# Kernel optimization log

Hardware: AMD Instinct MI355X
Metric: run time of the kernel (lower is better)

## Reference

```python
"""Two-layer interleaved hybrid decoder trunk (causal).

Layer i uses token mixer (i mod 2): 0 -> multi-scale retention (chunkwise recurrent form),
1 -> forgetting attention (softmax attention with cumulative log-forget-gate bias).
Every layer: macaron half-step SwiGLU, token mixer, macaron half-step SwiGLU, then a
Gemma-3n style gated per-layer input embedding. Pre-RMSNorm everywhere, one final RMSNorm.

Inputs:
  x            (BATCH, SEQ, D_MODEL)
  p            (DEPTH, BATCH, SEQ, D_PLE)
  norm_w       (DEPTH, 4, D_MODEL)           gains: ffn1, mixer, ffn2, per-layer-input gate
  ffn_w_in     (DEPTH, 2, D_MODEL, 2*D_FF)   [gate | up] for the two half FFNs
  ffn_w_out    (DEPTH, 2, D_FF, D_MODEL)
  ret_w_in     (N_RET, D_MODEL, RET_IN)      [q | k | v | g]
  ret_gn_w     (N_RET, RET_HEADS, RET_DV)
  ret_w_out    (N_RET, RET_HEADS*RET_DV, D_MODEL)
  fox_w_in     (N_FOX, D_MODEL, FOX_IN)      [q | k | v | forget logits]
  fox_b_f      (N_FOX, FOX_HEADS)
  fox_w_out    (N_FOX, D_MODEL, D_MODEL)
  ple_w_proj   (DEPTH, D_PLE, D_MODEL)
  ple_w_gate   (DEPTH, D_MODEL, D_MODEL)
  final_norm_w (D_MODEL,)
Output: (BATCH, SEQ, D_MODEL)
"""
import jax, jax.numpy as jnp
from jax import lax

D_MODEL = 1024
BATCH = 8
SEQ = 4096
DEPTH = 2

N_MIXERS = 2
N_RET = (DEPTH + 1) // 2
N_FOX = DEPTH // 2
D_PLE = 256
D_FF = 2816
EPS = 1e-6
RET_DK = 256
RET_HEADS = D_MODEL // RET_DK
RET_DV = 2 * RET_DK
RET_CHUNK = 128
ROPE_BASE = 10000.0
RET_IN = RET_HEADS * (2 * RET_DK + 2 * RET_DV)
FOX_DH = 64
FOX_HEADS = D_MODEL // FOX_DH
FOX_BLOCK = 128
FOX_IN = 3 * FOX_HEADS * FOX_DH + FOX_HEADS


def rmsnorm(x, w):
    xf = x.astype(jnp.float32)
    y = xf * lax.rsqrt(jnp.mean(xf * xf, axis=-1, keepdims=True) + EPS)
    return (y * w.astype(jnp.float32)).astype(x.dtype)


def swiglu(x, w_in, w_out):
    g, u = jnp.split(x @ w_in, 2, axis=-1)
    return (jax.nn.silu(g) * u) @ w_out


def rotary(x, pos):
    half = x.shape[-1] // 2
    inv_freq = ROPE_BASE ** (-jnp.arange(half, dtype=jnp.float32) / half)
    ang = pos[:, None] * inv_freq[None, :]
    cos = jnp.cos(ang)[None, :, None, :]
    sin = jnp.sin(ang)[None, :, None, :]
    xf = x.astype(jnp.float32)
    x1, x2 = xf[..., :half], xf[..., half:]
    return jnp.concatenate([x1 * cos - x2 * sin, x1 * sin + x2 * cos], axis=-1).astype(x.dtype)


def retention(h, w_in, gn_w, w_out):
    B, S, _ = h.shape
    H, DK, DV, C = RET_HEADS, RET_DK, RET_DV, RET_CHUNK
    NC = S // C
    q, k, v, g = jnp.split(h @ w_in, [H * DK, 2 * H * DK, 2 * H * DK + H * DV], axis=-1)
    pos = jnp.arange(S, dtype=jnp.float32)
    q = rotary(q.reshape(B, S, H, DK), pos)
    k = rotary(k.reshape(B, S, H, DK), pos) * (DK ** -0.5)
    v = v.reshape(B, S, H, DV)
    log_gamma = jnp.log1p(-jnp.exp2(-5.0 - jnp.arange(H, dtype=jnp.float32)))
    idx = jnp.arange(C, dtype=jnp.float32)
    diff = idx[:, None] - idx[None, :]
    decay_intra = jnp.where(diff[None] >= 0,
                            jnp.exp(log_gamma[:, None, None] * jnp.maximum(diff, 0.0)[None]), 0.0)
    zeta = jnp.exp(log_gamma[:, None] * (C - 1 - idx)[None, :])
    xi = jnp.exp(log_gamma[:, None] * (idx + 1)[None, :]).T
    gamma_c = jnp.exp(log_gamma * C)

    def to_chunks(t):
        return t.reshape(B, NC, C, H, t.shape[-1]).transpose(1, 0, 2, 3, 4)

    def step(state, inp):
        qc, kc, vc = inp
        qf, kf, vf = (t.astype(jnp.float32) for t in (qc, kc, vc))
        s = jnp.einsum('bqhd,bkhd->bhqk', qf, kf) * decay_intra[None]
        inner = jnp.einsum('bhqk,bkhe->bqhe', s, vf)
        cross = jnp.einsum('bqhd,bhde->bqhe', qf, state) * xi[None, :, :, None]
        new_state = gamma_c[None, :, None, None] * state + jnp.einsum('bkhd,hk,bkhe->bhde', kf, zeta, vf)
        return new_state, (inner + cross).astype(qc.dtype)

    state0 = jnp.zeros((B, H, DK, DV), jnp.float32)
    _, o = lax.scan(step, state0, (to_chunks(q), to_chunks(k), to_chunks(v)))
    o = o.transpose(1, 0, 2, 3, 4).reshape(B, S, H, DV)
    o = rmsnorm(o, gn_w)
    y = jax.nn.silu(g) * o.reshape(B, S, H * DV)
    return y @ w_out


def forgetting_attention(h, w_in, b_f, w_out):
    B, S, D = h.shape
    H, DH, Q = FOX_HEADS, FOX_DH, FOX_BLOCK
    NB = S // Q
    q, k, v, fz = jnp.split(h @ w_in, [H * DH, 2 * H * DH, 3 * H * DH], axis=-1)
    q = q.reshape(B, S, H, DH).transpose(0, 2, 1, 3)
    k = k.reshape(B, S, H, DH).transpose(0, 2, 1, 3)
    v = v.reshape(B, S, H, DH).transpose(0, 2, 1, 3)
    log_f = jax.nn.log_sigmoid(fz.astype(jnp.float32) + b_f.astype(jnp.float32))
    c = jnp.cumsum(log_f, axis=1).transpose(0, 2, 1)
    kpos = jnp.arange(S)
    scale = DH ** -0.5

    def block(i):
        start = i * Q
        qb = lax.dynamic_slice_in_dim(q, start, Q, axis=2)
        cb = lax.dynamic_slice_in_dim(c, start, Q, axis=2)
        logits = (jnp.einsum('bhqd,bhkd->bhqk', qb, k).astype(jnp.float32) * scale
                  + cb[..., None] - c[:, :, None, :])
        qpos = start + jnp.arange(Q)
        logits = jnp.where((kpos[None, :] <= qpos[:, None])[None, None], logits, -jnp.inf)
        w = jax.nn.softmax(logits, axis=-1)
        return jnp.einsum('bhqk,bhkd->bhqd', w.astype(v.dtype), v)

    o = lax.map(block, jnp.arange(NB))
    o = o.transpose(1, 0, 3, 2, 4).reshape(B, S, H * DH)
    return o @ w_out


def setup_inputs(seed: int = 0) -> dict:
    key = jax.random.key(seed)
    ks = jax.random.split(key, 14)
    f32 = jnp.float32
    nrm = lambda k, shape, fan: jax.random.normal(k, shape, f32) * (fan ** -0.5)
    return {
        "x": jax.random.normal(ks[0], (BATCH, SEQ, D_MODEL), f32),
        "p": jax.random.normal(ks[1], (DEPTH, BATCH, SEQ, D_PLE), f32),
        "norm_w": 1.0 + 0.02 * jax.random.normal(ks[2], (DEPTH, 4, D_MODEL), f32),
        "ffn_w_in": nrm(ks[3], (DEPTH, 2, D_MODEL, 2 * D_FF), D_MODEL),
        "ffn_w_out": nrm(ks[4], (DEPTH, 2, D_FF, D_MODEL), D_FF),
        "ret_w_in": nrm(ks[5], (N_RET, D_MODEL, RET_IN), D_MODEL),
        "ret_gn_w": 1.0 + 0.02 * jax.random.normal(ks[6], (N_RET, RET_HEADS, RET_DV), f32),
        "ret_w_out": nrm(ks[7], (N_RET, RET_HEADS * RET_DV, D_MODEL), RET_HEADS * RET_DV),
        "fox_w_in": nrm(ks[8], (N_FOX, D_MODEL, FOX_IN), D_MODEL),
        "fox_b_f": jax.random.uniform(ks[9], (N_FOX, FOX_HEADS), f32, 1.0, 4.0),
        "fox_w_out": nrm(ks[10], (N_FOX, D_MODEL, D_MODEL), D_MODEL),
        "ple_w_proj": nrm(ks[11], (DEPTH, D_PLE, D_MODEL), D_PLE),
        "ple_w_gate": nrm(ks[12], (DEPTH, D_MODEL, D_MODEL), D_MODEL),
        "final_norm_w": 1.0 + 0.02 * jax.random.normal(ks[13], (D_MODEL,), f32),
    }


def reference(x, p, norm_w, ffn_w_in, ffn_w_out, ret_w_in, ret_gn_w, ret_w_out,
              fox_w_in, fox_b_f, fox_w_out, ple_w_proj, ple_w_gate, final_norm_w):
    h = x
    for i in range(DEPTH):
        nw = norm_w[i]
        h = h + 0.5 * swiglu(rmsnorm(h, nw[0]), ffn_w_in[i, 0], ffn_w_out[i, 0])
        hn = rmsnorm(h, nw[1])
        j = i // N_MIXERS
        if i % N_MIXERS == 0:
            h = h + retention(hn, ret_w_in[j], ret_gn_w[j], ret_w_out[j])
        else:
            h = h + forgetting_attention(hn, fox_w_in[j], fox_b_f[j], fox_w_out[j])
        h = h + 0.5 * swiglu(rmsnorm(h, nw[2]), ffn_w_in[i, 1], ffn_w_out[i, 1])
        gate = jax.nn.sigmoid(rmsnorm(h, nw[3]) @ ple_w_gate[i])
        h = h + gate * (p[i] @ ple_w_proj[i])
    return rmsnorm(h, final_norm_w)
```

## Files before the change

### kernel.hip

```cpp
#include <hip/hip_runtime.h>
#include <hip/hip_cooperative_groups.h>
#include <cstdio>
#include <cstdint>
namespace cg = cooperative_groups;
namespace pg8 {
#define PG8_LAS __attribute__((address_space(3)))
typedef unsigned short bf16_t;
typedef short bf16x8 __attribute__((ext_vector_type(8)));
typedef float f32x4 __attribute__((ext_vector_type(4)));
typedef unsigned u32x4 __attribute__((ext_vector_type(4)));
constexpr int BM = 256, BK = 64, HALF = 128, HTB = HALF * BK * 2  , STAGE_BYTES = 8 * HTB, NXCD = 8, WGM = 8;

__host__ __device__ __forceinline__ int lds_byte(int r, int c) { const int st = (r >> 4) * 2 + (c >> 5), rr = r & 15, cc = c & 31, ob = rr * 64 + cc * 2; return st * 1024 + (ob ^ (((ob >> 9) & 1) << 5)); }
__host__ __device__ __forceinline__ void stage_rc(int b, int& R, int& C) { const int st = b / 1024, sb = b % 1024, swz = sb ^ (((sb >> 9) & 1) << 5); R = (st >> 1) * 16 + swz / 64; C = (st & 1) * 32 + (swz % 64) / 2; }
__host__ __device__ __forceinline__ int perm32(int rho) { const int n = rho >> 4, i = rho & 15; return 8 * (i >> 2) + 4 * n + (i & 3); }

struct Unit { int pm, pn; };
struct Gemm { const bf16_t* A; const bf16_t* Bt; int M, N, K; };

struct StaticOrder {
    int nM, nN, nwg, G, c;
    __host__ __device__ void init(int M, int N, int G_, int c_) { nM = M / BM; nN = N / BM; nwg = nM * nN; G = G_; c = c_; }
    __host__ __device__ bool next(int i, Unit& u) const {
        const long L = (long)i * G + c; if (L >= nwg) return false;
        int wgid = (int)L; { const int q = nwg / NXCD, r = nwg % NXCD, xcd = wgid % NXCD, off = wgid / NXCD; wgid = (xcd < r ? xcd * (q + 1) : r * (q + 1) + (xcd - r) * q) + off; }
        const int nig = WGM * nN, gid = wgid / nig, fm = gid * WGM, gsz = (nM - fm) < WGM ? (nM - fm) : WGM;
        u.pm = fm + ((wgid % nig) % gsz); u.pn = (wgid % nig) / gsz; return true;
    }
    __device__ __forceinline__ void a_ready(const Unit&) const {}
    __device__ __forceinline__ void done(const Unit&) const {}
};
__device__ __forceinline__ unsigned cvt_pk_bf16(float lo, float hi) { unsigned r; asm volatile("v_cvt_pk_bf16_f32 %0, %1, %2" : "=v"(r) : "v"(lo), "v"(hi)); return r; }
__device__ __forceinline__ u32x4 pack8(const f32x4 v0, const f32x4 v1) { u32x4 w; w.x = cvt_pk_bf16(v0[0], v0[1]); w.y = cvt_pk_bf16(v0[2], v0[3]); w.z = cvt_pk_bf16(v1[0], v1[1]); w.w = cvt_pk_bf16(v1[2], v1[3]); return w; }
__device__ __forceinline__ float bflo(unsigned u) { return __uint_as_float(u << 16); }
__device__ __forceinline__ float bfhi(unsigned u) { return __uint_as_float(u & 0xffff0000u); }
__device__ __forceinline__ void unpack8(const u32x4 w, f32x4& v0, f32x4& v1) { v0 = (f32x4){bflo(w.x), bfhi(w.x), bflo(w.y), bfhi(w.y)}; v1 = (f32x4){bflo(w.z), bfhi(w.z), bflo(w.w), bfhi(w.w)}; }
__device__ __forceinline__ float sigm(float x) { return __builtin_amdgcn_rcpf(1.0f + __builtin_amdgcn_exp2f(-1.4426950408889634f * x)); }
__device__ __forceinline__ f32x4 silu4(const f32x4 x) { return (f32x4){x[0] * sigm(x[0]), x[1] * sigm(x[1]), x[2] * sigm(x[2]), x[3] * sigm(x[3])}; }
__device__ __forceinline__ f32x4 sigm4(const f32x4 x) { return (f32x4){sigm(x[0]), sigm(x[1]), sigm(x[2]), sigm(x[3])}; }
__device__ __forceinline__ float rinv_of(const float* ss, int r) { return 1.0f / sqrtf(ss[r] * (1.0f / 1024.0f) + 1e-6f); }
#define EPI_ARGS const f32x4 (&acc)[2][2][4][2], const Unit& u, int wr, int wc, int fr, int fq
#define EPI_ROWS(ai, m) (u.pm * BM + (ai) * HALF + wr * 64 + (m) * 16 + fr)

struct EpiSwiglu { static constexpr bool PERM = true, AFTER_DRAIN = false; bf16_t* act; const float* ss;
    __device__ __forceinline__ void operator()(EPI_ARGS) const {
        const int col0 = u.pn * HALF + wc * 32 + 8 * fq;
#pragma unroll
        for (int ai = 0; ai < 2; ++ai)
#pragma unroll
            for (int m = 0; m < 4; ++m) { const int r = EPI_ROWS(ai, m); const float ri = rinv_of(ss, r);
                const f32x4 a0 = silu4(acc[ai][0][m][0] * ri) * (acc[ai][1][m][0] * ri), a1 = silu4(acc[ai][0][m][1] * ri) * (acc[ai][1][m][1] * ri);
                *(u32x4*)(act + (size_t)r * 2816 + col0) = pack8(a0, a1); }
    }
};
struct EpiRes { static constexpr bool PERM = true, AFTER_DRAIN = false; const float* hin; float* hout; bf16_t* hb; float* ssn; float scale;
    __device__ __forceinline__ void operator()(EPI_ARGS) const {
#pragma unroll
        for (int ai = 0; ai < 2; ++ai)
#pragma unroll
            for (int m = 0; m < 4; ++m) { const int r = EPI_ROWS(ai, m); float sq = 0.f;
#pragma unroll
                for (int bj = 0; bj < 2; ++bj) { const size_t off = (size_t)r * 1024 + u.pn * BM + bj * HALF + wc * 32 + 8 * fq;
                    const f32x4 v0 = *(const f32x4*)(hin + off) + acc[ai][bj][m][0] * scale, v1 = *(const f32x4*)(hin + off + 4) + acc[ai][bj][m][1] * scale;
                    *(f32x4*)(hout + off) = v0; *(f32x4*)(hout + off + 4) = v1; *(u32x4*)(hb + off) = pack8(v0, v1);
                    sq += (v0[0] * v0[0] + v0[1] * v0[1]) + (v0[2] * v0[2] + v0[3] * v0[3]) + (v1[0] * v1[0] + v1[1] * v1[1]) + (v1[2] * v1[2] + v1[3] * v1[3]); }
                sq += __shfl_xor(sq, 16); sq += __shfl_xor(sq, 32); if (fq == 0) atomicAdd(ssn + r, sq); }
    }
};
struct EpiPle { static constexpr bool PERM = true, AFTER_DRAIN = false; const float* hin; float* hout; bf16_t* hb; float* ssn; const float* ss; const bf16_t* pp;
    __device__ __forceinline__ void operator()(EPI_ARGS) const {
#pragma unroll
        for (int ai = 0; ai < 2; ++ai)
#pragma unroll
            for (int m = 0; m < 4; ++m) { const int r = EPI_ROWS(ai, m); const float ri = rinv_of(ss, r); float sq = 0.f;
#pragma unroll
                for (int bj = 0; bj < 2; ++bj) { const size_t off = (size_t)r * 1024 + u.pn * BM + bj * HALF + wc * 32 + 8 * fq;
                    f32x4 p0, p1; unpack8(*(const u32x4*)(pp + off), p0, p1);
                    const f32x4 v0 = *(const f32x4*)(hin + off) + sigm4(acc[ai][bj][m][0] * ri) * p0, v1 = *(const f32x4*)(hin + off + 4) + sigm4(acc[ai][bj][m][1] * ri) * p1;
                    *(f32x4*)(hout + off) = v0; *(f32x4*)(hout + off + 4) = v1; *(u32x4*)(hb + off) = pack8(v0, v1);
                    sq += (v0[0] * v0[0] + v0[1] * v0[1]) + (v0[2] * v0[2] + v0[3] * v0[3]) + (v1[0] * v1[0] + v1[1] * v1[1]) + (v1[2] * v1[2] + v1[3] * v1[3]); }
                sq += __shfl_xor(sq, 16); sq += __shfl_xor(sq, 32); if (fq == 0) atomicAdd(ssn + r, sq); }
    }
};
struct EpiPlain { static constexpr bool PERM = true, AFTER_DRAIN = false; bf16_t* O; int ldc; const float* ss; int split_cols; size_t split_stride; float scale0;
    __device__ __forceinline__ void operator()(EPI_ARGS) const {
        int colt = u.pn * BM; bf16_t* base = O; float sc = 1.f;
        if (split_cols) { const int t = colt / split_cols; base += (size_t)t * split_stride; colt -= t * split_cols; if (t == 0) sc = scale0; }
// ... 332 lines not shown
      if(__builtin_expect(__any(rm>(float)THRL),0)){ const float dl=__builtin_fmaxf(rm,0.f); mhat+=dl; \
        _Pragma("unroll") for(int r=0;r<16;++r){C0[r]-=dl;C1[r]-=dl;} \
        const float f=__builtin_amdgcn_exp2f(-dl); l_reg*=f; if(hi==0)wsf[r32]=f; resc=true; } } \
    SBAR(); \
    GAPB(o[0]=__builtin_amdgcn_mfma_f32_32x32x16_bf16(PAF(0),VFR(0),o[0],0,0,0), C0,0); \
    GAPB(o[1]=__builtin_amdgcn_mfma_f32_32x32x16_bf16(PAF(0),VFR(4),o[1],0,0,0), C0,4); \
    KRD(GL,0); GAPB(o[0]=__builtin_amdgcn_mfma_f32_32x32x16_bf16(PAF(1),VFR(1),o[0],0,0,0), C0,8); \
    KRD(GL,1); GAPB(o[1]=__builtin_amdgcn_mfma_f32_32x32x16_bf16(PAF(1),VFR(5),o[1],0,0,0), C0,12); \
    KRD(GL,2); GAPB(o[0]=__builtin_amdgcn_mfma_f32_32x32x16_bf16(PAF(2),VFR(2),o[0],0,0,0), C1,0); \
    KRD(GL,3); GAPB(o[1]=__builtin_amdgcn_mfma_f32_32x32x16_bf16(PAF(2),VFR(6),o[1],0,0,0), C1,4); \
    GAPB(o[0]=__builtin_amdgcn_mfma_f32_32x32x16_bf16(PAF(3),VFR(3),o[0],0,0,0), C1,8); \
    GAPB(o[1]=__builtin_amdgcn_mfma_f32_32x32x16_bf16(PAF(3),VFR(7),o[1],0,0,0), C1,12); \
    }while(0)
  int t=1;
  #undef CMASK
  #define CMASK(P0,P1,t) do{}while(0)
  for(;t+5<NT;t+=2){
    STEP(pB0,pB1,pA0,pA1,t,true,true,true);     WAIT_BAR(2); RESC(); ROT();
    STEP(pA0,pA1,pB0,pB1,t+1,true,true,true);   WAIT_BAR(2); RESC(); ROT();
  }
  #undef CMASK
  #define CMASK(P0,P1,t) do{int jb_=(t)-(NT-4); if(jb_>=0)cmask(P0,P1,jb_,qrel,hi);}while(0)
  #define ENDW(tt) do{ if((tt)+3<NT){WAIT_BAR(2);} else if((tt)+2<NT){WAIT_BAR(1);} else {WAIT_BAR(0);} }while(0)
  for(;t+1<NT;t+=2){
    STEP(pB0,pB1,pA0,pA1,t,(t+3<NT),(t+1<NT),(t+1<NT));       ENDW(t);   RESC(); ROT();
    STEP(pA0,pA1,pB0,pB1,t+1,(t+4<NT),(t+2<NT),(t+2<NT));     ENDW(t+1); RESC(); ROT();
  }
  STEP(pB0,pB1,pA0,pA1,NT-1,false,false,false); RESC();
  { float sacc=pB0[0]+pB0[1]; _Pragma("unroll") for(int r=2;r<16;++r)sacc+=pB0[r]; _Pragma("unroll") for(int r=0;r<16;++r)sacc+=pB1[r]; l_reg+=sacc;
    pw0=(u32x4){PKW(pB0,0),PKW(pB0,2),PKW(pB0,4),PKW(pB0,6)};pw1=(u32x4){PKW(pB0,8),PKW(pB0,10),PKW(pB0,12),PKW(pB0,14)};pw2=(u32x4){PKW(pB1,0),PKW(pB1,2),PKW(pB1,4),PKW(pB1,6)};pw3=(u32x4){PKW(pB1,8),PKW(pB1,10),PKW(pB1,12),PKW(pB1,14)};
    SBAR(); pv(o,vb0+sl_cur,PAF(0),PAF(1),PAF(2),PAF(3)); }
  #undef PKW
  #undef PAF
  #undef VFR
  #undef PIN
  #undef MX3
  #undef GAPA
  #undef GAPB
  #undef EX
  #undef VRD
  #undef KRD
  #undef STEP
  #undef ENDW
  {auto rr=__builtin_amdgcn_permlane32_swap(__float_as_uint(l_reg),__float_as_uint(l_reg),false,false);l_reg=__uint_as_float(rr[0])+__uint_as_float(rr[1]);}
  if(hi==0)wsf[32+r32]=l_reg;asm volatile("s_waitcnt lgkmcnt(0)":::"memory");
  float rli[16];
  #pragma unroll
  for(int r=0;r<16;++r)rli[r]=__builtin_amdgcn_rcpf(wsf[32+crow(r,hi)]);
  bf16*Ow=O+(rowbase+q0+wid*QBLK)*DM+h*D;
  { bf16*stg=(bf16*)(shm+LDS_OST)+wid*2048;
    #pragma unroll
    for(int r=0;r<16;++r){const int orow=crow(r,hi);
      #pragma unroll
      for(int d0=0;d0<2;++d0)stg[orow*64+d0*32+r32]=__float2bfloat16(o[d0][r]*rli[r]);}
    asm volatile("s_waitcnt lgkmcnt(0)":::"memory");
    #pragma unroll
    for(int i=0;i<4;++i){const int row=i*8+(lane>>3),ch=lane&7; const u32x4 v=*(const u32x4*)(stg+row*64+ch*8); ATTN_STORE16(Ow+(long)row*DM+ch*8,v);} }
  asm volatile("s_waitcnt lgkmcnt(0)\n\ts_barrier":::"memory");
  #undef BIASC
  #undef DMA_K
  #undef DMA_V
  #undef CMASK
  #undef START
  #undef RESC
  #undef ROT
}
constexpr int ATTN_LDS_BYTES=LDS_BYTES;
struct AttnTensors { const bf16* Q; const bf16* K; const bf16* V; bf16* O; };
struct AttnUnit { int bh; int qb; };
struct StaticOrder {
  int vcu;
  __device__ __forceinline__ explicit StaticOrder(int grid,int block):vcu((block%8)*(grid/8)+block/8){}
  __device__ __forceinline__ bool next(int i,AttnUnit&u)const{ if(i>=8)return false; const int p=vcu&1; u.bh=vcu>>1; const int base=4*(i>>1); u.qb=(i&1)?base+3-p:base+p; return true; }
  __device__ __forceinline__ void a_ready(const AttnUnit&)const{}
  __device__ __forceinline__ void done(const AttnUnit&)const{}
};
template<class Sched,int THRL=8> __device__ __forceinline__ void attn_phase(char*lds,const AttnTensors&T,const Sched&S){
  AttnUnit u;
  for(int i=0;S.next(i,u);++i){ S.a_ready(u); attn_unit<THRL>(u.bh/NHEAD,u.bh%NHEAD,u.qb,T.Q,T.K,T.V,T.O,lds); S.done(u); }
}
#undef SBAR
#undef WAIT_BAR
}
constexpr int BATCH = 8, SEQ = 4096, DM = 1024, T = BATCH * SEQ, DFF = 2816, DPLE = 256;
constexpr int NWAVES = 8;
#define GAS __attribute__((address_space(1)))
#define LAS __attribute__((address_space(3)))
typedef unsigned short bf16;
typedef unsigned v4u __attribute__((ext_vector_type(4)));
typedef unsigned v2u __attribute__((ext_vector_type(2)));
typedef float f32x4 __attribute__((ext_vector_type(4)));
typedef short bf16x8 __attribute__((ext_vector_type(8)));
typedef short v4i16 __attribute__((ext_vector_type(4)));
__device__ __forceinline__ unsigned f2bf(float f) { unsigned u = __builtin_bit_cast(unsigned, f); return (u + 0x7fffu + ((u >> 16) & 1u)) >> 16; }
__device__ __forceinline__ unsigned pk2(float lo, float hi) { return f2bf(lo) | (f2bf(hi) << 16); }

constexpr size_t MiB = 1u << 20;
constexpr size_t WS_SS = 0;
constexpr size_t WS_HSS = 1280 * 1024;
constexpr size_t WS_LOGF = 2 * MiB;
constexpr size_t WS_ROPE = 4 * MiB;
constexpr size_t WS_WFFI = 8 * MiB;
constexpr size_t WS_WFFO = 52 * MiB;
constexpr size_t WS_WRIN = 74 * MiB;
constexpr size_t WS_WRG = 82 * MiB;
constexpr size_t WS_WRO = 86 * MiB;
constexpr size_t WS_WFIN = 90 * MiB;
constexpr size_t WS_WFZ = 96 * MiB;
constexpr size_t WS_WFO = 97 * MiB;
constexpr size_t WS_WPG = 99 * MiB;
constexpr size_t WS_WPP = 103 * MiB;
constexpr size_t WS_HB = 104 * MiB;
constexpr size_t WS_PB = 168 * MiB;
constexpr size_t WS_POOL = 200 * MiB;
constexpr size_t WS_END = 456 * MiB;
constexpr int LDS_BYTES = 147456, RING_BYTES = 131072;

namespace ret {
constexpr int KP = 544, VP = 144, PPI = 144;
constexpr int L_K = 0, L_V = L_K + 64 * KP, L_P = L_V + 64 * VP, L_ST = L_P + 64 * PPI, L_END = L_ST + 64 * KP;
static_assert(L_END <= RING_BYTES, "retention LDS");
#define MFMA16(a, b, c) __builtin_amdgcn_mfma_f32_16x16x32_bf16((a), (b), (c), 0, 0, 0)
__device__ __forceinline__ bf16x8 trfrag(const LAS char* p, int pitch) {
    const v4i16 lo = __builtin_amdgcn_ds_read_tr16_b64_v4i16((LAS v4i16*)p), hi = __builtin_amdgcn_ds_read_tr16_b64_v4i16((LAS v4i16*)(p + 4 * pitch));
    return (bf16x8){lo[0], lo[1], lo[2], lo[3], hi[0], hi[1], hi[2], hi[3]};
}
__device__ __forceinline__ void ret_phase(LAS char* L, const bf16* Qt, const bf16* Kt, bf16* VO, float* hss, int vcu) {
    int tid_ = threadIdx.x; asm volatile("" : "+v"(tid_));
    const int tid = tid_, lane = tid & 63, w = __builtin_amdgcn_readfirstlane(tid >> 6), m16 = lane & 15, g = lane >> 4, q4 = m16 >> 2, p4 = lane & 3;
    const int ib = w >> 1, half = w & 1;
    const int bh = vcu >> 3, es = vcu & 7, b = bh >> 2, h = bh & 3;
    const float lg = log2f(1.0f - exp2f(-5.0f - (float)h)), gC = exp2f(64.0f * lg);
    const size_t tok0 = (size_t)b * SEQ;
    const bf16* kbase = Kt + tok0 * 1024 + h * 256 + (size_t)(tid >> 5) * 1024 + (tid & 31) * 8;
    const bf16* vbase = VO + tok0 * 2048 + h * 512 + es * 64 + (size_t)(tid >> 3) * 2048 + (tid & 7) * 8;
    const bf16* qbase = Qt + tok0 * 1024 + h * 256 + (size_t)(16 * ib + m16) * 1024 + 8 * g;
    for (int i = tid; i < 64 * KP / 16; i += 512) *(LAS v4u*)(L + L_ST + 16 * i) = (v4u){0u, 0u, 0u, 0u};
    f32x4 st[2][4];
#pragma unroll
    for (int a = 0; a < 2; ++a)
#pragma unroll
        for (int e = 0; e < 4; ++e) st[a][e] = (f32x4){0.f, 0.f, 0.f, 0.f};
    v4u kreg[4], vreg; bf16x8 qn[8];
#define RET_LOAD(c) do { _Pragma("unroll") for (int u_ = 0; u_ < 4; ++u_) kreg[u_] = *(const v4u*)(kbase + (size_t)((c) * 64 + 16 * u_) * 1024); \
        vreg = *(const v4u*)(vbase + (size_t)(c) * 64 * 2048); \
        _Pragma("unroll") for (int s_ = 0; s_ < 8; ++s_) qn[s_] = *(const bf16x8*)(qbase + (size_t)(c) * 64 * 1024 + 32 * s_); } while (0)
    RET_LOAD(0);
    const int troff_k = (8 * g + q4) * KP + 8 * p4, troff_v = (8 * g + q4) * VP + 8 * p4;
    for (int c = 0; c < 64; ++c) {
#pragma unroll
        for (int u_ = 0; u_ < 4; ++u_) *(LAS v4u*)(L + L_K + ((tid >> 5) + 16 * u_) * KP + (tid & 31) * 16) = kreg[u_];
        *(LAS v4u*)(L + L_V + (tid >> 3) * VP + (tid & 7) * 16) = vreg;
        bf16x8 qf[8];
#pragma unroll
        for (int s = 0; s < 8; ++s) qf[s] = qn[s];
        __syncthreads();
        if (c + 1 < 64) RET_LOAD(c + 1);
#pragma unroll
        for (int jj = 0; jj < 2; ++jj) { const int jb = 2 * half + jj; f32x4 sa = (f32x4){0.f, 0.f, 0.f, 0.f};
#pragma unroll
            for (int s = 0; s < 8; ++s) { const bf16x8 a = *(const LAS bf16x8*)(L + L_K + (16 * jb + m16) * KP + (32 * s + 8 * g) * 2); sa = MFMA16(a, qf[s], sa); }
            const int il = 16 * ib + m16, j0 = 16 * jb + 4 * g;
            const float s0 = (j0 + 0 <= il) ? sa[0] : 0.f, s1 = (j0 + 1 <= il) ? sa[1] : 0.f, s2 = (j0 + 2 <= il) ? sa[2] : 0.f, s3 = (j0 + 3 <= il) ? sa[3] : 0.f;
            *(LAS v2u*)(L + L_P + il * PPI + j0 * 2) = (v2u){pk2(s0, s1), pk2(s2, s3)}; }
        f32x4 oa[2];
#pragma unroll
        for (int ee = 0; ee < 2; ++ee) { const int eb = 2 * half + ee; oa[ee] = (f32x4){0.f, 0.f, 0.f, 0.f};
#pragma unroll
            for (int s = 0; s < 8; ++s) { const bf16x8 a = *(const LAS bf16x8*)(L + L_ST + (16 * eb + m16) * KP + (32 * s + 8 * g) * 2); oa[ee] = MFMA16(a, qf[s], oa[ee]); } }
        __syncthreads();
        bf16x8 vt[2][4];
#pragma unroll
        for (int ks = 0; ks < 2; ++ks)
#pragma unroll
            for (int eb = 0; eb < 4; ++eb) vt[ks][eb] = trfrag(L + L_V + (32 * ks) * VP + (16 * eb) * 2 + troff_v, VP);
#pragma unroll
        for (int ks = 0; ks < 2; ++ks) { const bf16x8 pf = *(const LAS bf16x8*)(L + L_P + (16 * ib + m16) * PPI + (32 * ks + 8 * g) * 2);
            if (half == 0) { oa[0] = MFMA16(vt[ks][0], pf, oa[0]); oa[1] = MFMA16(vt[ks][1], pf, oa[1]); }
            else           { oa[0] = MFMA16(vt[ks][2], pf, oa[0]); oa[1] = MFMA16(vt[ks][3], pf, oa[1]); } }
        { const size_t tok = tok0 + (size_t)c * 64 + 16 * ib + m16; float sq = 0.f;
#pragma unroll
            for (int ee = 0; ee < 2; ++ee) { const f32x4 o = oa[ee]; sq += (o[0] * o[0] + o[1] * o[1]) + (o[2] * o[2] + o[3] * o[3]);
                *(v2u*)(VO + tok * 2048 + h * 512 + es * 64 + 16 * (2 * half + ee) + 4 * g) = (v2u){pk2(o[0], o[1]), pk2(o[2], o[3])}; }
            sq += __shfl_xor(sq, 16); sq += __shfl_xor(sq, 32); if (g == 0) atomicAdd(hss + tok * 4 + h, sq); }
#pragma unroll
        for (int ks = 0; ks < 2; ++ks)
#pragma unroll
            for (int dd = 0; dd < 2; ++dd) { const bf16x8 kt = trfrag(L + L_K + (32 * ks) * KP + (16 * (2 * w + dd)) * 2 + troff_k, KP);
#pragma unroll
                for (int eb = 0; eb < 4; ++eb) st[dd][eb] = MFMA16(kt, vt[ks][eb], st[dd][eb]); }
#pragma unroll
        for (int dd = 0; dd < 2; ++dd)
#pragma unroll
            for (int eb = 0; eb < 4; ++eb) { st[dd][eb] = st[dd][eb] * gC; const f32x4 s = st[dd][eb];
                *(LAS v2u*)(L + L_ST + (16 * eb + m16) * KP + (16 * (2 * w + dd) + 4 * g) * 2) = (v2u){pk2(s[0], s[1]), pk2(s[2], s[3])}; }
        __syncthreads();
    }
#undef RET_LOAD
}
}

struct Args { const float* in[14]; float* out; unsigned char* ws; };
struct Frame { LAS unsigned char* lds; int tid, lane, wave, vcu, G; };

__device__ __forceinline__ float wave_sum(float v) {
#pragma unroll
    for (int o = 1; o < 64; o <<= 1) v += __shfl_xor(v, o);
    return v;
}
__device__ __forceinline__ void prep_item(const float* W, int K, int Nsrc, bf16* WT, int rows, int mode, int coloff, const float* ks, LAS float* scr, int item, int lane) {
    const int nblk = rows / 32, kb = item / nblk, nb = item % nblk, k0 = 64 * kb, n0 = 32 * nb;
    const int src0 = mode ? (((n0 >> 7) & 1) * DFF + 128 * (n0 >> 8) + (n0 & 127)) : (coloff + n0);
#pragma unroll 8
    for (int i = 0; i < 32; ++i) { const int kk = 2 * i + (lane >> 5); scr[kk * 33 + (lane & 31)] = W[(size_t)(k0 + kk) * Nsrc + src0 + (lane & 31)]; }
    asm volatile("s_waitcnt lgkmcnt(0)" ::: "memory");
    const int c = lane & 7;
    float sc[8];
#pragma unroll
    for (int x = 0; x < 8; ++x) sc[x] = ks ? ks[k0 + 8 * c + x] : 1.0f;
#pragma unroll
    for (int j = 0; j < 4; ++j) { const int n = (lane >> 3) + 8 * j; const LAS float* s = scr + (8 * c) * 33 + n;
        v4u o; o.x = pk2(s[0 * 33] * sc[0], s[1 * 33] * sc[1]); o.y = pk2(s[2 * 33] * sc[2], s[3 * 33] * sc[3]); o.z = pk2(s[4 * 33] * sc[4], s[5 * 33] * sc[5]); o.w = pk2(s[6 * 33] * sc[6], s[7 * 33] * sc[7]);
        *(v4u*)(WT + (size_t)(n0 + n) * K + k0 + 8 * c) = o; }
    asm volatile("s_waitcnt lgkmcnt(0)" ::: "memory");
}
#define PREP(Wp, K_, Nsrc_, WTp, rows_, mode_, coloff_, ksp) do { const int nit_ = ((K_) / 64) * ((rows_) / 32); \
    for (int it_ = gw; it_ < nit_; it_ += NGW) prep_item((Wp), (K_), (Nsrc_), (WTp), (rows_), (mode_), (coloff_), (ksp), scr, it_, F.lane); } while (0)

typedef const volatile __attribute__((address_space(4))) unsigned long long* kargp_t;
#define KARG(i) ((unsigned long long)(*((kargp_t)__builtin_amdgcn_kernarg_segment_ptr() + (i))))
#define KIN(i) ((const float*)KARG(i))
#define KOUT ((float*)KARG(14))
#define KWS ((unsigned char*)KARG(15))
#define GEMM_PHASE(EpiT, Aop, Bop, N_, K_, Eobj) do { pg8::Gemm g_{(const pg8::bf16_t*)(Aop), (const pg8::bf16_t*)(Bop), T, (N_), (K_)}; pg8::StaticOrder S_; S_.init(T, (N_), F.G, (int)blockIdx.x); \
        pg8::gemm_phase<EpiT, pg8::StaticOrder, true, true>(F.lds, g_, S_, (Eobj)); } while (0)

__device__ __forceinline__ void p0_prologue(const Frame& F) {
    unsigned char* ws = KWS;
    const float* norm_w = KIN(2);
    float* SS = (float*)(ws + WS_SS); float* HSS = (float*)(ws + WS_HSS);
    const int gw = F.vcu * NWAVES + F.wave, NGW = F.G * NWAVES, gtid = gw * 64 + F.lane, NGT = NGW * 64;
    LAS float* scr = (LAS float*)(F.lds + F.wave * 16384);
    for (int i = gtid; i < 8 * T + 4 * T; i += NGT) { if (i < 8 * T) SS[T + i] = 0.f; else HSS[i - 8 * T] = 0.f; }
    { float* ROPE = (float*)(ws + WS_ROPE);
      for (int i = gtid; i < 4096 * 128; i += NGT) { const int pos = i >> 7, j = i & 127;
        const float inv = exp2f(-(float)j * (13.287712379549449f / 128.0f)); const float ang = (float)pos * inv;
        double tr = (double)ang * 0.15915494309189535; tr -= rint(tr); const float tf = (float)tr;
        ROPE[2 * i] = __builtin_amdgcn_cosf(tf); ROPE[2 * i + 1] = __builtin_amdgcn_sinf(tf); } }
    { const float* x = KIN(0); bf16* HB = (bf16*)(ws + WS_HB);
      for (int m = gw; m < T; m += NGW) {
        const f32x4* xr = (const f32x4*)(x + (size_t)m * DM) + F.lane; float s = 0.f; unsigned long long* o8 = (unsigned long long*)(HB + (size_t)m * DM) + F.lane;
#pragma unroll
        for (int j = 0; j < 4; ++j) { const f32x4 v = xr[64 * j]; s += (v.x * v.x + v.y * v.y) + (v.z * v.z + v.w * v.w); o8[64 * j] = (unsigned long long)pk2(v.x, v.y) | ((unsigned long long)pk2(v.z, v.w) << 32); }
        s = wave_sum(s); if (F.lane == 0) SS[m] = s; } }
    { const float* pin = KIN(1); bf16* PB = (bf16*)(ws + WS_PB);
      for (int i = gtid; i < 2 * T * DPLE / 4; i += NGT) { const f32x4 v = ((const f32x4*)pin)[i]; ((unsigned long long*)PB)[i] = (unsigned long long)pk2(v.x, v.y) | ((unsigned long long)pk2(v.z, v.w) << 32); } }
    { const float* fox_w_in = KIN(8); bf16* WFZ = (bf16*)(ws + WS_WFZ);
      for (int i = gtid; i < 16 * 1024; i += NGT) { const int n = i >> 10, k = i & 1023; WFZ[i] = (bf16)f2bf(fox_w_in[(size_t)k * 3088 + 3072 + n] * norm_w[(4 + 1) * DM + k]); } }
#pragma unroll 1
    for (int fi = 0; fi < 4; ++fi) { const int li = fi >> 1, f = fi & 1;
        PREP(KIN(3) + (size_t)fi * DM * 2 * DFF, DM, 2 * DFF, (bf16*)(ws + WS_WFFI) + (size_t)fi * 2 * DFF * DM, 2 * DFF, 1, 0, norm_w + (li * 4 + (f ? 2 : 0)) * DM);
        PREP(KIN(4) + (size_t)fi * DFF * DM, DFF, DM, (bf16*)(ws + WS_WFFO) + (size_t)fi * DM * DFF, DM, 0, 0, (const float*)nullptr); }
    PREP(KIN(5), DM, 6144, (bf16*)(ws + WS_WRIN), 4096, 0, 0, norm_w + 1 * DM);
    PREP(KIN(5), DM, 6144, (bf16*)(ws + WS_WRG), 2048, 0, 4096, norm_w + 1 * DM);
    PREP(KIN(7), 2048, DM, (bf16*)(ws + WS_WRO), DM, 0, 0, (const float*)nullptr);
    PREP(KIN(8), DM, 3088, (bf16*)(ws + WS_WFIN), 3072, 0, 0, norm_w + (4 + 1) * DM);
    PREP(KIN(10), DM, DM, (bf16*)(ws + WS_WFO), DM, 0, 0, (const float*)nullptr);
#pragma unroll 1
    for (int li = 0; li < 2; ++li) {
        PREP(KIN(12) + (size_t)li * DM * DM, DM, DM, (bf16*)(ws + WS_WPG) + (size_t)li * DM * DM, DM, 0, 0, norm_w + (li * 4 + 3) * DM);
        PREP(KIN(11) + (size_t)li * DPLE * DM, DPLE, DM, (bf16*)(ws + WS_WPP) + (size_t)li * DM * DPLE, DM, 0, 0, (const float*)nullptr); }
}

template <int FI, int SITE, bool FIRST, bool WITH_PP> __device__ __forceinline__ void ffn_half(const Frame& F, cg::grid_group& grid) {
    { unsigned char* ws = KWS; pg8::EpiSwiglu E{(pg8::bf16_t*)(ws + WS_POOL), (const float*)(ws + WS_SS) + (size_t)SITE * T};
      GEMM_PHASE(pg8::EpiSwiglu, ws + WS_HB, (bf16*)(ws + WS_WFFI) + (size_t)FI * 2 * DFF * DM, 2 * DFF, DM, E); }
    grid.sync();
    { unsigned char* ws = KWS; float* hres = KOUT; pg8::EpiRes E{FIRST ? KIN(0) : (const float*)hres, hres, (pg8::bf16_t*)(ws + WS_HB), (float*)(ws + WS_SS) + (size_t)(SITE + 1) * T, 0.5f};
      GEMM_PHASE(pg8::EpiRes, ws + WS_POOL, (bf16*)(ws + WS_WFFO) + (size_t)FI * DM * DFF, DM, DFF, E); }
    if (WITH_PP) { unsigned char* ws = KWS; constexpr int LI = FI >> 1; pg8::EpiPlain E{(pg8::bf16_t*)(ws + WS_POOL + 176 * MiB), DM, (const float*)nullptr, 0, 0, 1.0f};
      GEMM_PHASE(pg8::EpiPlain, (bf16*)(ws + WS_PB) + (size_t)LI * T * DPLE, (bf16*)(ws + WS_WPP) + (size_t)LI * DM * DPLE, DM, DPLE, E); }
    grid.sync();
}
template <int LI> __device__ __forceinline__ void ple_phase(const Frame& F, cg::grid_group& grid) {
    { unsigned char* ws = KWS; float* hres = KOUT; float* SS = (float*)(ws + WS_SS);
      pg8::EpiPle E{hres, hres, (pg8::bf16_t*)(ws + WS_HB), SS + (size_t)(4 * LI + 4) * T, SS + (size_t)(4 * LI + 3) * T, (const pg8::bf16_t*)(ws + WS_POOL + 176 * MiB)};
      GEMM_PHASE(pg8::EpiPle, ws + WS_HB, (bf16*)(ws + WS_WPG) + (size_t)LI * DM * DM, DM, DM, E); }
    grid.sync();
}
__device__ __forceinline__ void retention_mixer(const Frame& F, cg::grid_group& grid) {
    { unsigned char* ws = KWS; pg8::EpiRetIn E{(pg8::bf16_t*)(ws + WS_POOL), (pg8::bf16_t*)(ws + WS_POOL + 64 * MiB), (pg8::bf16_t*)(ws + WS_POOL + 128 * MiB), (const float*)(ws + WS_SS) + T, (const float*)(ws + WS_ROPE)};
      GEMM_PHASE(pg8::EpiRetIn, ws + WS_HB, ws + WS_WRIN, 4096, DM, E); }
    grid.sync();
    { unsigned char* ws = KWS; ret::ret_phase((LAS char*)F.lds, (const bf16*)(ws + WS_POOL), (const bf16*)(ws + WS_POOL + 64 * MiB), (bf16*)(ws + WS_POOL + 128 * MiB), (float*)(ws + WS_HSS), F.vcu); }
    grid.sync();
    { unsigned char* ws = KWS; pg8::EpiRetGate E{(pg8::bf16_t*)(ws + WS_POOL + 128 * MiB), (const float*)(ws + WS_SS) + T, (const float*)(ws + WS_HSS), KIN(6)};
      GEMM_PHASE(pg8::EpiRetGate, ws + WS_HB, ws + WS_WRG, 2048, DM, E); }
    grid.sync();
    { unsigned char* ws = KWS; float* hres = KOUT; pg8::EpiRes E{hres, hres, (pg8::bf16_t*)(ws + WS_HB), (float*)(ws + WS_SS) + 2 * (size_t)T, 1.0f};
      GEMM_PHASE(pg8::EpiRes, ws + WS_POOL + 128 * MiB, ws + WS_WRO, DM, 2048, E); }
    grid.sync();
}
__device__ __forceinline__ void fox_mixer(const Frame& F, cg::grid_group& grid, unsigned char* lds_generic) {
    { unsigned char* ws = KWS; pg8::EpiPlain E{(pg8::bf16_t*)(ws + WS_POOL), DM, (const float*)(ws + WS_SS) + 5 * (size_t)T, DM, (size_t)(64 * MiB / 2), attn_body::C2};
      GEMM_PHASE(pg8::EpiPlain, ws + WS_HB, ws + WS_WFIN, 3072, DM, E); }
    { unsigned char* ws = KWS; const bf16* HB = (const bf16*)(ws + WS_HB); const bf16* WFZ = (const bf16*)(ws + WS_WFZ); float* LOGF = (float*)(ws + WS_LOGF); const float* ssm = (const float*)(ws + WS_SS) + 5 * (size_t)T; const float* fox_b_f = KIN(9);
      const int gw = F.vcu * NWAVES + F.wave, NGW = F.G * NWAVES;
      for (int task = gw; task < T / 16; task += NGW) {
        const int m16 = F.lane & 15, g = F.lane >> 4; f32x4 a4 = (f32x4){0.f, 0.f, 0.f, 0.f};
        const bf16* ar = HB + (size_t)(16 * task + m16) * DM + 8 * g; const bf16* br = WFZ + (size_t)m16 * DM + 8 * g;
#pragma unroll 8
        for (int s = 0; s < 32; ++s) a4 = __builtin_amdgcn_mfma_f32_16x16x32_bf16(*(const bf16x8*)(ar + 32 * s), *(const bf16x8*)(br + 32 * s), a4, 0, 0, 0);
        const float bfh = fox_b_f[m16];
#pragma unroll
        for (int r = 0; r < 4; ++r) { const int t = 16 * task + 4 * g + r; const float z = a4[r] * pg8::rinv_of(ssm, t) + bfh;
            LOGF[(size_t)t * 16 + m16] = fminf(z, 0.f) - log1pf(__expf(-fabsf(z))); } } }
    grid.sync();
    {
        unsigned char* ws = KWS; const float* LOGF = (const float*)(ws + WS_LOGF);
        const int bh = F.vcu >> 1, b = bh >> 4, h = bh & 15; LAS float* nb = (LAS float*)(F.lds + attn_body::LDS_NB); LAS float* wtot = (LAS float*)(F.lds + attn_body::LDS_WS);
        float v[8]; float run = 0.f;
#pragma unroll
        for (int q = 0; q < 8; ++q) { run += LOGF[((size_t)b * SEQ + 8 * F.tid + q) * 16 + h]; v[q] = run; }
        float incl = run;
#pragma unroll
        for (int o = 1; o < 64; o <<= 1) { const float y = __shfl_up(incl, o); if (F.lane >= o) incl += y; }
        if (F.lane == 63) wtot[F.wave] = incl;
        __syncthreads();
        float off = incl - run;
        for (int w2 = 0; w2 < F.wave; ++w2) off += wtot[w2];
#pragma unroll
        for (int q = 0; q < 8; ++q) nb[8 * F.tid + q] = -(off + v[q]) * 1.4426950408889634f;
        __syncthreads();
        const attn_body::bf16* FQ = (const attn_body::bf16*)(ws + WS_POOL);
        const attn_body::AttnTensors AT{FQ, FQ + (size_t)T * DM, FQ + (size_t)2 * T * DM, (attn_body::bf16*)FQ};
        const attn_body::StaticOrder S((int)F.G, (int)blockIdx.x);
        attn_body::attn_phase<attn_body::StaticOrder>((char*)lds_generic, AT, S);
    }
    grid.sync();
    { unsigned char* ws = KWS; float* hres = KOUT; pg8::EpiRes E{hres, hres, (pg8::bf16_t*)(ws + WS_HB), (float*)(ws + WS_SS) + 6 * (size_t)T, 1.0f};
      GEMM_PHASE(pg8::EpiRes, ws + WS_POOL, ws + WS_WFO, DM, DM, E); }
    grid.sync();
}

__global__ void __launch_bounds__(NWAVES * 64, 2) hybrid_fwd(Args args) {
    extern __shared__ __attribute__((aligned(16))) unsigned char lds[];
    cg::grid_group grid = cg::this_grid();
    Frame F; F.lds = (LAS unsigned char*)lds; F.tid = threadIdx.x; F.lane = F.tid & 63; F.wave = __builtin_amdgcn_readfirstlane(F.tid >> 6);
    F.G = gridDim.x; { const int bx = blockIdx.x; F.vcu = (F.G % 8 == 0) ? (bx % 8) * (F.G / 8) + bx / 8 : bx; }
    p0_prologue(F);
    grid.sync();
    ffn_half<0, 0, true, false>(F, grid);
    retention_mixer(F, grid);
    ffn_half<1, 2, false, true>(F, grid);
    ple_phase<0>(F, grid);
    ffn_half<2, 4, false, false>(F, grid);
    fox_mixer(F, grid, lds);
    ffn_half<3, 6, false, true>(F, grid);
    ple_phase<1>(F, grid);
    { float* hres = KOUT; const float* final_norm_w = KIN(13); const int gw = F.vcu * NWAVES + F.wave, NGW = F.G * NWAVES;
      for (int m = gw; m < T; m += NGW) {
        f32x4* xr = (f32x4*)(hres + (size_t)m * DM) + F.lane; const f32x4* wr = (const f32x4*)final_norm_w + F.lane; f32x4 v[4]; float s = 0.f;
#pragma unroll
        for (int j = 0; j < 4; ++j) { v[j] = xr[64 * j]; s += (v[j].x * v[j].x + v[j].y * v[j].y) + (v[j].z * v[j].z + v[j].w * v[j].w); }
        const float ri = 1.0f / sqrtf(wave_sum(s) * (1.0f / DM) + 1e-6f);
#pragma unroll
        for (int j = 0; j < 4; ++j) xr[64 * j] = v[j] * ri * wr[64 * j];
      } }
}

extern "C" void kernel_launch(void* const* d_in, const int* in_sizes, int n_in, void* d_out, int out_size, void* d_ws, size_t ws_size, hipStream_t stream) {
    static int grid = 0;
    if (grid == 0) {
        if (n_in != 14 || out_size != T * DM || ws_size < WS_END) { fprintf(stderr, "kernel_launch: unexpected shapes (n_in %d out %d ws %zu)\n", n_in, out_size, ws_size); grid = -1; return; }
        int dev = 0, cus = 0, per_cu = 0;
        if (hipGetDevice(&dev) != hipSuccess || hipDeviceGetAttribute(&cus, hipDeviceAttributeMultiprocessorCount, dev) != hipSuccess) { grid = -1; return; }
        if (hipFuncSetAttribute((const void*)hybrid_fwd, hipFuncAttributeMaxDynamicSharedMemorySize, LDS_BYTES) != hipSuccess) { fprintf(stderr, "kernel_launch: hipFuncSetAttribute failed\n"); grid = -1; return; }
        if (hipOccupancyMaxActiveBlocksPerMultiprocessor(&per_cu, (const void*)hybrid_fwd, NWAVES * 64, LDS_BYTES) != hipSuccess || per_cu < 1) { fprintf(stderr, "kernel_launch: occupancy query says %d\n", per_cu); per_cu = 1; }
        (void)hipGetLastError();
        grid = cus * 1;
    }
    if (grid < 0) return;
    Args a{};
    for (int i = 0; i < 14; ++i) a.in[i] = (const float*)d_in[i];
    a.out = (float*)d_out; a.ws = (unsigned char*)d_ws;
    void* kargs[] = {&a};
    hipError_t e = hipLaunchCooperativeKernel((const void*)hybrid_fwd, dim3(grid), dim3(NWAVES * 64), kargs, LDS_BYTES, stream);
    if (e != hipSuccess) fprintf(stderr, "cooperative launch failed: %s (grid %d)\n", hipGetErrorString(e), grid);
}
```

Baseline: 5.041 ms.

## Replace cooperative grid syncs with hierarchical per-XCD atomic barrier

Replaces most cg grid.sync() calls between phases with a custom two-level barrier. Blocks first synchronise within their XCD through per-XCD atomic counters, then one representative per XCD joins a top-level counter. The counters live in a workspace region that is zeroed by a memset before each launch. The intent is to cut the cost of the many grid-wide barriers in this persistent kernel, at the price of spin/timeout logic, an extra memset launch, and a risk of memory-ordering bugs across XCDs.

```diff
diff --git a/kernel.hip b/kernel.hip
--- a/kernel.hip
+++ b/kernel.hip
@@ -3,6 +3,8 @@
 #include <cstdio>
 #include <cstdint>
 namespace cg = cooperative_groups;
+#define GAS __attribute__((address_space(1)))
+#define LAS __attribute__((address_space(3)))
 namespace pg8 {
 #define PG8_LAS __attribute__((address_space(3)))
 typedef unsigned short bf16_t;
@@ -501,10 +503,75 @@
 #undef SBAR
 #undef WAIT_BAR
 }
+#define XB_TMO      128
+#define XB_XCNT(j)  (256  + 64 * (j))
+#define XB_XSUB(j)  (1280 + 64 * (j))
+#define XB_XGEN(j)  (2304 + 64 * (j))
+#define XB_TOP      3328
+#define XB_TOPGEN   3392
+#define XCD_BAR_WORDS 3456
+#define XB_SPIN_CAP (1u << 18)
+
+__device__ __forceinline__ unsigned xb_ld(unsigned* p)              { return __hip_atomic_load(p, __ATOMIC_RELAXED, __HIP_MEMORY_SCOPE_AGENT); }
+__device__ __forceinline__ unsigned xb_add(unsigned* p, unsigned v) { return __hip_atomic_fetch_add(p, v, __ATOMIC_RELAXED, __HIP_MEMORY_SCOPE_AGENT); }
+__device__ __forceinline__ unsigned xb_xcc_id() { return (unsigned)__builtin_amdgcn_s_getreg((3 << 11) | 20) & 0xFu; }
+#define XB_SPIN(cond, bar) do { unsigned _sp = 0; while (cond) { __builtin_amdgcn_s_sleep(1); \
+    if ((++_sp & 255u) == 0u) { if (xb_ld(&(bar)[XB_TMO])) break; if (_sp > XB_SPIN_CAP) { atomicAdd(&(bar)[XB_TMO], 1u); break; } } } } while (0)
+
+struct XcdBarrier {
+    unsigned* bar; unsigned x;
+    volatile LAS unsigned* st;
+};
+
+__device__ __forceinline__ XcdBarrier xcd_barrier_post(unsigned* bar, volatile LAS unsigned* st) {
+    XcdBarrier b; b.bar = bar; b.x = xb_xcc_id(); b.st = st;
+    if (threadIdx.x == 0) (void)xb_add(&bar[XB_XCNT(b.x)], 1u);
+    return b;
+}
+__device__ __forceinline__ void xcd_barrier_complete(unsigned* bar, unsigned x, unsigned& nloc, unsigned& nx) {
+    const unsigned G = gridDim.x * gridDim.y * gridDim.z;
+    unsigned sum, cnt, mine, sp = 0u;
+    for (;;) {
+        sum = 0u; cnt = 0u; mine = 0u;
+#pragma unroll
+        for (unsigned j = 0; j < 16; ++j) { const unsigned c = xb_ld(&bar[XB_XCNT(j)]); sum += c; cnt += (c > 0u) ? 1u : 0u; mine = (j == x) ? c : mine; }
+        if (sum == G) break;
+        __builtin_amdgcn_s_sleep(1);
+        if ((++sp & 255u) == 0u) { if (xb_ld(&bar[XB_TMO])) break; if (sp > XB_SPIN_CAP) { atomicAdd(&bar[XB_TMO], 1u); break; } }
+    }
+    nloc = mine > 0u ? mine : 1u; nx = cnt > 0u ? cnt : 1u;
+}
+
+__device__ __forceinline__ void xcd_barrier(const XcdBarrier& b) {
+    asm volatile("s_waitcnt vmcnt(0)" ::: "memory");
+    __syncthreads();
+    if (threadIdx.x == 0) {
+        unsigned* bar = b.bar;
+        __builtin_amdgcn_s_waitcnt(0);
+        unsigned nloc = b.st[0], nx = b.st[1];
+        if (nloc == 0u) { xcd_barrier_complete(bar, b.x, nloc, nx); b.st[0] = nloc; b.st[1] = nx; }
+        const unsigned old = xb_add(&bar[XB_XSUB(b.x)], 1u);
+        const unsigned gen = old / nloc;
+        if (old + 1u == (gen + 1u) * nloc) {
+            __builtin_amdgcn_fence(__ATOMIC_RELEASE, "agent");
+            asm volatile("s_waitcnt vmcnt(0)" ::: "memory");
+            const unsigned og = xb_add(&bar[XB_TOP], 1u);
+            const unsigned tg = og / nx;
+            if (og + 1u == (tg + 1u) * nx) xb_add(&bar[XB_TOPGEN], 1u);
+            else XB_SPIN(xb_ld(&bar[XB_TOPGEN]) == tg, bar);
+            __builtin_amdgcn_fence(__ATOMIC_ACQUIRE, "agent");
+            xb_add(&bar[XB_XGEN(b.x)], 1u);
+            asm volatile("s_waitcnt vmcnt(0)" ::: "memory");
+        } else {
+            XB_SPIN(xb_ld(&bar[XB_XGEN(b.x)]) == gen, bar);
+            __builtin_amdgcn_fence(__ATOMIC_ACQUIRE, "agent");
+            asm volatile("s_waitcnt vmcnt(0)" ::: "memory");
+        }
+    }
+    __syncthreads();
+}
 constexpr int BATCH = 8, SEQ = 4096, DM = 1024, T = BATCH * SEQ, DFF = 2816, DPLE = 256;
 constexpr int NWAVES = 8;
-#define GAS __attribute__((address_space(1)))
-#define LAS __attribute__((address_space(3)))
 typedef unsigned short bf16;
 typedef unsigned v4u __attribute__((ext_vector_type(4)));
 typedef unsigned v2u __attribute__((ext_vector_type(2)));
@@ -517,6 +584,7 @@
 constexpr size_t MiB = 1u << 20;
 constexpr size_t WS_SS = 0;
 constexpr size_t WS_HSS = 1280 * 1024;
+constexpr size_t WS_BAR = 1856 * 1024;
 constexpr size_t WS_LOGF = 2 * MiB;
 constexpr size_t WS_ROPE = 4 * MiB;
 constexpr size_t WS_WFFI = 8 * MiB;
@@ -651,6 +719,7 @@
 #define KIN(i) ((const float*)KARG(i))
 #define KOUT ((float*)KARG(14))
 #define KWS ((unsigned char*)KARG(15))
+#define SEAM() do { XcdBarrier b_; b_.bar = (unsigned*)(KWS + WS_BAR); b_.x = xb_xcc_id(); b_.st = (volatile LAS unsigned*)(F.lds + RING_BYTES) + 8; xcd_barrier(b_); } while (0)
 #define GEMM_PHASE(EpiT, Aop, Bop, N_, K_, Eobj) do { pg8::Gemm g_{(const pg8::bf16_t*)(Aop), (const pg8::bf16_t*)(Bop), T, (N_), (K_)}; pg8::StaticOrder S_; S_.init(T, (N_), F.G, (int)blockIdx.x); \
         pg8::gemm_phase<EpiT, pg8::StaticOrder, true, true>(F.lds, g_, S_, (Eobj)); } while (0)
 
@@ -694,31 +763,31 @@
 template <int FI, int SITE, bool FIRST, bool WITH_PP> __device__ __forceinline__ void ffn_half(const Frame& F, cg::grid_group& grid) {
     { unsigned char* ws = KWS; pg8::EpiSwiglu E{(pg8::bf16_t*)(ws + WS_POOL), (const float*)(ws + WS_SS) + (size_t)SITE * T};
       GEMM_PHASE(pg8::EpiSwiglu, ws + WS_HB, (bf16*)(ws + WS_WFFI) + (size_t)FI * 2 * DFF * DM, 2 * DFF, DM, E); }
-    grid.sync();
+    SEAM();
     { unsigned char* ws = KWS; float* hres = KOUT; pg8::EpiRes E{FIRST ? KIN(0) : (const float*)hres, hres, (pg8::bf16_t*)(ws + WS_HB), (float*)(ws + WS_SS) + (size_t)(SITE + 1) * T, 0.5f};
       GEMM_PHASE(pg8::EpiRes, ws + WS_POOL, (bf16*)(ws + WS_WFFO) + (size_t)FI * DM * DFF, DM, DFF, E); }
     if (WITH_PP) { unsigned char* ws = KWS; constexpr int LI = FI >> 1; pg8::EpiPlain E{(pg8::bf16_t*)(ws + WS_POOL + 176 * MiB), DM, (const float*)nullptr, 0, 0, 1.0f};
       GEMM_PHASE(pg8::EpiPlain, (bf16*)(ws + WS_PB) + (size_t)LI * T * DPLE, (bf16*)(ws + WS_WPP) + (size_t)LI * DM * DPLE, DM, DPLE, E); }
-    grid.sync();
+    SEAM();
 }
 template <int LI> __device__ __forceinline__ void ple_phase(const Frame& F, cg::grid_group& grid) {
     { unsigned char* ws = KWS; float* hres = KOUT; float* SS = (float*)(ws + WS_SS);
       pg8::EpiPle E{hres, hres, (pg8::bf16_t*)(ws + WS_HB), SS + (size_t)(4 * LI + 4) * T, SS + (size_t)(4 * LI + 3) * T, (const pg8::bf16_t*)(ws + WS_POOL + 176 * MiB)};
       GEMM_PHASE(pg8::EpiPle, ws + WS_HB, (bf16*)(ws + WS_WPG) + (size_t)LI * DM * DM, DM, DM, E); }
-    grid.sync();
+    SEAM();
 }
 __device__ __forceinline__ void retention_mixer(const Frame& F, cg::grid_group& grid) {
     { unsigned char* ws = KWS; pg8::EpiRetIn E{(pg8::bf16_t*)(ws + WS_POOL), (pg8::bf16_t*)(ws + WS_POOL + 64 * MiB), (pg8::bf16_t*)(ws + WS_POOL + 128 * MiB), (const float*)(ws + WS_SS) + T, (const float*)(ws + WS_ROPE)};
       GEMM_PHASE(pg8::EpiRetIn, ws + WS_HB, ws + WS_WRIN, 4096, DM, E); }
-    grid.sync();
+    SEAM();
     { unsigned char* ws = KWS; ret::ret_phase((LAS char*)F.lds, (const bf16*)(ws + WS_POOL), (const bf16*)(ws + WS_POOL + 64 * MiB), (bf16*)(ws + WS_POOL + 128 * MiB), (float*)(ws + WS_HSS), F.vcu); }
-    grid.sync();
+    SEAM();
     { unsigned char* ws = KWS; pg8::EpiRetGate E{(pg8::bf16_t*)(ws + WS_POOL + 128 * MiB), (const float*)(ws + WS_SS) + T, (const float*)(ws + WS_HSS), KIN(6)};
       GEMM_PHASE(pg8::EpiRetGate, ws + WS_HB, ws + WS_WRG, 2048, DM, E); }
-    grid.sync();
+    SEAM();
     { unsigned char* ws = KWS; float* hres = KOUT; pg8::EpiRes E{hres, hres, (pg8::bf16_t*)(ws + WS_HB), (float*)(ws + WS_SS) + 2 * (size_t)T, 1.0f};
       GEMM_PHASE(pg8::EpiRes, ws + WS_POOL + 128 * MiB, ws + WS_WRO, DM, 2048, E); }
-    grid.sync();
+    SEAM();
 }
 __device__ __forceinline__ void fox_mixer(const Frame& F, cg::grid_group& grid, unsigned char* lds_generic) {
     { unsigned char* ws = KWS; pg8::EpiPlain E{(pg8::bf16_t*)(ws + WS_POOL), DM, (const float*)(ws + WS_SS) + 5 * (size_t)T, DM, (size_t)(64 * MiB / 2), attn_body::C2};
@@ -734,7 +803,7 @@
 #pragma unroll
         for (int r = 0; r < 4; ++r) { const int t = 16 * task + 4 * g + r; const float z = a4[r] * pg8::rinv_of(ssm, t) + bfh;
             LOGF[(size_t)t * 16 + m16] = fminf(z, 0.f) - log1pf(__expf(-fabsf(z))); } } }
-    grid.sync();
+    SEAM();
     {
         unsigned char* ws = KWS; const float* LOGF = (const float*)(ws + WS_LOGF);
         const int bh = F.vcu >> 1, b = bh >> 4, h = bh & 15; LAS float* nb = (LAS float*)(F.lds + attn_body::LDS_NB); LAS float* wtot = (LAS float*)(F.lds + attn_body::LDS_WS);
@@ -756,10 +825,10 @@
         const attn_body::StaticOrder S((int)F.G, (int)blockIdx.x);
         attn_body::attn_phase<attn_body::StaticOrder>((char*)lds_generic, AT, S);
     }
-    grid.sync();
+    SEAM();
     { unsigned char* ws = KWS; float* hres = KOUT; pg8::EpiRes E{hres, hres, (pg8::bf16_t*)(ws + WS_HB), (float*)(ws + WS_SS) + 6 * (size_t)T, 1.0f};
       GEMM_PHASE(pg8::EpiRes, ws + WS_POOL, ws + WS_WFO, DM, DM, E); }
-    grid.sync();
+    SEAM();
 }
 
 __global__ void __launch_bounds__(NWAVES * 64, 2) hybrid_fwd(Args args) {
@@ -767,8 +836,15 @@
     cg::grid_group grid = cg::this_grid();
     Frame F; F.lds = (LAS unsigned char*)lds; F.tid = threadIdx.x; F.lane = F.tid & 63; F.wave = __builtin_amdgcn_readfirstlane(F.tid >> 6);
     F.G = gridDim.x; { const int bx = blockIdx.x; F.vcu = (F.G % 8 == 0) ? (bx % 8) * (F.G / 8) + bx / 8 : bx; }
+    if (F.tid < 64) ((LAS unsigned*)(F.lds + RING_BYTES))[F.tid] = 0u;
+    __syncthreads();
+    (void)xcd_barrier_post((unsigned*)(KWS + WS_BAR), (volatile LAS unsigned*)(F.lds + RING_BYTES) + 8);
     p0_prologue(F);
     grid.sync();
+#ifdef PROBE_P0
+    p0_prologue(F);
+    SEAM();
+#endif
     ffn_half<0, 0, true, false>(F, grid);
     retention_mixer(F, grid);
     ffn_half<1, 2, false, true>(F, grid);
@@ -777,6 +853,10 @@
     fox_mixer(F, grid, lds);
     ffn_half<3, 6, false, true>(F, grid);
     ple_phase<1>(F, grid);
+#ifdef PROBE_SYNC
+#pragma unroll 1
+    for (int i_ = 0; i_ < PROBE_SYNC; ++i_) grid.sync();
+#endif
     { float* hres = KOUT; const float* final_norm_w = KIN(13); const int gw = F.vcu * NWAVES + F.wave, NGW = F.G * NWAVES;
       for (int m = gw; m < T; m += NGW) {
         f32x4* xr = (f32x4*)(hres + (size_t)m * DM) + F.lane; const f32x4* wr = (const f32x4*)final_norm_w + F.lane; f32x4 v[4]; float s = 0.f;
@@ -800,6 +880,7 @@
         grid = cus * 1;
     }
     if (grid < 0) return;
+    if (hipMemsetAsync((char*)d_ws + WS_BAR, 0, 16384, stream) != hipSuccess) { fprintf(stderr, "kernel_launch: memset failed\n"); return; }
     Args a{};
     for (int i = 0; i < 14; ++i) a.in[i] = (const float*)d_in[i];
     a.out = (float*)d_out; a.ws = (unsigned char*)d_ws;
```

Measured after the change: 4.680 ms. 1.08x faster.
